# Optimization experiments

Hardware: AMD Instinct MI355X
Metric: run time of the kernel (lower is better)

The kernel has to match this reference:

```python
"""Hybrid decoder layer (Hymba-style parallel head groups) with two causal token mixers.

Each layer is a single mixer sub-layer with sandwich RMSNorm and adaLN conditioning:
  shift, scale, gate = split(W_ada silu(c) + b_ada)
  h   = RMSNorm_pre(x) * (1 + scale) + shift
  P   = h @ W_in   (one combined projection, columns partitioned among head groups)
  gMLP groups  : u * (tril(W_s) LN(v) + b) within 128-position chunks, times silu(gate_g)
  retention    : multi-scale decayed retention (chunkwise recurrent), GroupNorm, times silu(gate_r)
  y   = RMSNorm_post(concat(gmlp, retention) @ W_out)
  x  <- x + gate * y

Inputs : x (BATCH, SEQ, D_MODEL) f32, c (BATCH, D_MODEL) f32, positions (BATCH, SEQ) int32,
         per-layer parameters stacked along a leading DEPTH axis.
Output : (BATCH, SEQ, D_MODEL).
"""
import jax, jax.numpy as jnp
from jax import lax
import numpy as np

D_MODEL = 1024
BATCH = 16
SEQ = 2048
DEPTH = 1

CHUNK = 128
MIX_WIDTH = D_MODEL
GMLP_WIDTH = MIX_WIDTH // 2
GMLP_GROUP_DIM = 128
N_GMLP_GROUPS = GMLP_WIDTH // GMLP_GROUP_DIM
RET_WIDTH = MIX_WIDTH - GMLP_WIDTH
RET_HEAD_DIM = 128
N_RET_HEADS = RET_WIDTH // RET_HEAD_DIM
ROPE_THETA = 10000.0
EPS = 1e-6
PROJ_SIZES = [GMLP_WIDTH, GMLP_WIDTH, GMLP_WIDTH, RET_WIDTH, RET_WIDTH, RET_WIDTH, RET_WIDTH]
PROJ_WIDTH = sum(PROJ_SIZES)
PROJ_SPLITS = [int(i) for i in np.cumsum(PROJ_SIZES)[:-1]]


def rmsnorm(x, g):
    xf = x.astype(jnp.float32)
    y = xf * lax.rsqrt(jnp.mean(xf * xf, axis=-1, keepdims=True) + EPS)
    return (y * g.astype(jnp.float32)).astype(x.dtype)


def group_layernorm(x, g):
    xf = x.astype(jnp.float32)
    mu = jnp.mean(xf, axis=-1, keepdims=True)
    var = jnp.mean(jnp.square(xf - mu), axis=-1, keepdims=True)
    return ((xf - mu) * lax.rsqrt(var + EPS) * g.astype(jnp.float32)).astype(x.dtype)


def rotary(x, positions):
    half = x.shape[-1] // 2
    inv_freq = 1.0 / (ROPE_THETA ** (jnp.arange(half, dtype=jnp.float32) / half))
    ang = positions.astype(jnp.float32)[..., None] * inv_freq
    cos = jnp.cos(ang)[:, :, None, :].astype(x.dtype)
    sin = jnp.sin(ang)[:, :, None, :].astype(x.dtype)
    x1, x2 = x[..., :half], x[..., half:]
    return jnp.concatenate([x1 * cos - x2 * sin, x2 * cos + x1 * sin], axis=-1)


def gmlp_branch(u, v, gate, ln_g, w_s, b_s):
    B, S, _ = u.shape
    nc = S // CHUNK
    v = v.reshape(B, nc, CHUNK, N_GMLP_GROUPS, GMLP_GROUP_DIM)
    v = group_layernorm(v, ln_g.reshape(N_GMLP_GROUPS, GMLP_GROUP_DIM))
    causal = jnp.tril(jnp.ones((CHUNK, CHUNK), dtype=w_s.dtype))
    ws = w_s * causal[None]
    mixed = jnp.einsum('gts,bnsgd->bntgd', ws, v) + b_s.T[None, None, :, :, None]
    out = u.reshape(B, nc, CHUNK, N_GMLP_GROUPS, GMLP_GROUP_DIM) * mixed
    return out.reshape(B, S, GMLP_WIDTH) * jax.nn.silu(gate)


def retention_branch(q, k, v, gate, positions, gn_g):
    B, S, _ = q.shape
    nc = S // CHUNK
    H, Dh = N_RET_HEADS, RET_HEAD_DIM
    q = rotary(q.reshape(B, S, H, Dh), positions)
    k = rotary(k.reshape(B, S, H, Dh), positions) * (Dh ** -0.5)
    v = v.reshape(B, S, H, Dh)
    q = q.reshape(B, nc, CHUNK, H, Dh)
    k = k.reshape(B, nc, CHUNK, H, Dh)
    v = v.reshape(B, nc, CHUNK, H, Dh)

    log_gamma = jnp.log(1.0 - 2.0 ** (-5.0 - jnp.arange(H, dtype=jnp.float32)))
    idx = jnp.arange(CHUNK, dtype=jnp.float32)
    diff = idx[:, None] - idx[None, :]
    decay_mask = jnp.where(diff[None] >= 0,
                           jnp.exp(jnp.maximum(diff, 0.0)[None] * log_gamma[:, None, None]),
                           0.0)

    scores = jnp.einsum('bnqhd,bnkhd->bnhqk', q, k) * decay_mask[None, None]
    intra = jnp.einsum('bnhqk,bnkhe->bnqhe', scores, v)

    k_decay = jnp.exp((CHUNK - 1.0 - idx)[:, None] * log_gamma[None, :])
    kv_chunk = jnp.einsum('bnkhd,bnkhe,kh->bnhde', k, v, k_decay)
    chunk_decay = jnp.exp(CHUNK * log_gamma)[None, :, None, None]

    def step(state, kv):
        return state * chunk_decay + kv, state

    init = jnp.zeros_like(kv_chunk[:, 0])
    _, states = lax.scan(step, init, jnp.moveaxis(kv_chunk, 1, 0))
    states = jnp.moveaxis(states, 0, 1)

    q_decay = jnp.exp((idx + 1.0)[:, None] * log_gamma[None, :])
    cross = jnp.einsum('bnqhd,bnhde,qh->bnqhe', q, states, q_decay)

    o = (intra + cross).reshape(B, S, H, Dh)
    o = group_layernorm(o, gn_g.reshape(H, Dh)).astype(gate.dtype)
    return o.reshape(B, S, RET_WIDTH) * jax.nn.silu(gate)


def hybrid_layer(x, c, positions, w_ada, b_ada, g_pre, w_in, gmlp_ln_g, gmlp_ws, gmlp_bs,
                 ret_gn_g, w_out, g_post):
    mod = jnp.einsum('bd,de->be', jax.nn.silu(c), w_ada) + b_ada
    shift, scale, gate = jnp.split(mod, 3, axis=-1)
    h = rmsnorm(x, g_pre) * (1.0 + scale[:, None, :]) + shift[:, None, :]
    proj = jnp.einsum('bsd,de->bse', h, w_in)
    gu, gv, gg, rq, rk, rv, rg = jnp.split(proj, PROJ_SPLITS, axis=-1)
    y_gmlp = gmlp_branch(gu, gv, gg, gmlp_ln_g, gmlp_ws, gmlp_bs)
    y_ret = retention_branch(rq, rk, rv, rg, positions, ret_gn_g)
    y = jnp.concatenate([y_gmlp, y_ret], axis=-1)
    y = rmsnorm(jnp.einsum('bsm,md->bsd', y, w_out), g_post)
    return x + gate[:, None, :] * y


def setup_inputs(seed: int = 0) -> dict:
    key = jax.random.key(seed)
    ks = jax.random.split(key, 14)
    f32 = jnp.float32
    x = jax.random.normal(ks[0], (BATCH, SEQ, D_MODEL), f32)
    c = jax.random.normal(ks[1], (BATCH, D_MODEL), f32)
    positions = jnp.broadcast_to(jnp.arange(SEQ, dtype=jnp.int32)[None, :], (BATCH, SEQ))
    w_ada = jax.random.normal(ks[2], (DEPTH, D_MODEL, 3 * D_MODEL), f32) * (0.5 * D_MODEL ** -0.5)
    b_ada = jax.random.normal(ks[3], (DEPTH, 3 * D_MODEL), f32) * 0.02
    g_pre = 1.0 + 0.02 * jax.random.normal(ks[4], (DEPTH, D_MODEL), f32)
    w_in = jax.random.normal(ks[5], (DEPTH, D_MODEL, PROJ_WIDTH), f32) * (D_MODEL ** -0.5)
    gmlp_ln_g = 1.0 + 0.02 * jax.random.normal(ks[6], (DEPTH, GMLP_WIDTH), f32)
    gmlp_ws = jax.random.normal(ks[7], (DEPTH, N_GMLP_GROUPS, CHUNK, CHUNK), f32) * (CHUNK ** -0.5)
    gmlp_bs = 1.0 + 0.02 * jax.random.normal(ks[8], (DEPTH, N_GMLP_GROUPS, CHUNK), f32)
    ret_gn_g = 1.0 + 0.02 * jax.random.normal(ks[9], (DEPTH, RET_WIDTH), f32)
    w_out = jax.random.normal(ks[10], (DEPTH, MIX_WIDTH, D_MODEL), f32) * (MIX_WIDTH ** -0.5)
    g_post = 1.0 + 0.02 * jax.random.normal(ks[11], (DEPTH, D_MODEL), f32)
    return {"x": x, "c": c, "positions": positions, "w_ada": w_ada, "b_ada": b_ada,
            "g_pre": g_pre, "w_in": w_in, "gmlp_ln_g": gmlp_ln_g, "gmlp_ws": gmlp_ws,
            "gmlp_bs": gmlp_bs, "ret_gn_g": ret_gn_g, "w_out": w_out, "g_post": g_post}


def reference(x, c, positions, w_ada, b_ada, g_pre, w_in, gmlp_ln_g, gmlp_ws, gmlp_bs,
              ret_gn_g, w_out, g_post):
    for layer in range(DEPTH):
        x = hybrid_layer(x, c, positions, w_ada[layer], b_ada[layer], g_pre[layer], w_in[layer],
                         gmlp_ln_g[layer], gmlp_ws[layer], gmlp_bs[layer], ret_gn_g[layer],
                         w_out[layer], g_post[layer])
    return x
```

## Files before the change

kernel.hip:

```cpp
#include <hip/hip_runtime.h>
#include <stdint.h>
#include <stdio.h>

typedef __attribute__((ext_vector_type(8))) short bf16x8;
typedef __attribute__((ext_vector_type(4))) float f32x4;
typedef unsigned short u16;
#define DEVFN __device__ __forceinline__
#define NTHREADS 512
#define LAS __attribute__((address_space(3)))

#define OFF_BAR    0ull
#define OFF_MOD    16384ull
#define OFF_WINF   262144ull
#define OFF_WOUTF  7602176ull
#define OFF_WS     9699328ull
#define OFF_H      16777216ull
#define OFF_Y      83886080ull
#define OFF_QD     150994944ull
#define OFF_SG     184549376ull
#define OFF_INTRA  218103808ull
#define OFF_KV     285212672ull
#define OFF_ST     OFF_KV
#define OFF_TAB    385875968ull
#define OFF_Z      (OFF_H + 33554432ull)

#define SM_SMALL   139264
#define SM_BARW    147456
#define SM_TOTAL   (147456 + 16)

struct P {
    const float* x; const float* c; const int* pos; const float* w_ada; const float* b_ada; const float* g_pre;
    const float* w_in; const float* ln_g; const float* gws; const float* gbs; const float* gn_g; const float* w_out;
    const float* g_post; float* out; char* ws;
    int ph_lo, ph_hi;
};

typedef __attribute__((ext_vector_type(2))) __bf16 bf2_t;
DEVFN u16 f2bf(float f) { return __builtin_bit_cast(u16, (__bf16)f); }
DEVFN float bf2f(u16 h) { return __uint_as_float(((uint32_t)h) << 16); }
DEVFN uint32_t pack2(float a, float b) { bf2_t v = {(__bf16)a, (__bf16)b}; return __builtin_bit_cast(uint32_t, v); }
DEVFN void lds_barrier() { asm volatile("s_waitcnt lgkmcnt(0)\n\ts_barrier" ::: "memory"); }
DEVFN uint2 pack4(float a, float b, float c, float d) { uint2 r; r.x = pack2(a, b); r.y = pack2(c, d); return r; }
DEVFN float silu(float x) { return x * __builtin_amdgcn_rcpf(1.0f + __expf(-x)); }
template <int CTRL> DEVFN float dppf(float v) { return __int_as_float(__builtin_amdgcn_update_dpp(0, __float_as_int(v), CTRL, 0xF, 0xF, true)); }
DEVFN float red16(float v) { v += dppf<0x128>(v); v += dppf<0x124>(v); v += dppf<0x4E>(v); v += dppf<0xB1>(v); return v; }
DEVFN float red4(float v) { v += dppf<0x4E>(v); v += dppf<0xB1>(v); return v; }
DEVFN float swap2(float v) { return dppf<0x4E>(v); }
DEVFN float swap1(float v) { return __int_as_float(__builtin_amdgcn_update_dpp(0, __float_as_int(v), 0xB1, 0xF, 0xF, true)); }
DEVFN uint32_t pair_pack(float a, float b, int odd) {
    const float recv = swap1(odd ? a : b);
    return odd ? pack2(recv, b) : pack2(a, recv);
}
DEVFN int swz(int row, int chunk) { return row * 256 + ((chunk ^ (row & 15)) << 4); }
DEVFN bf16x8 frag(const char* base, int tile, int ks, int fr, int fq) {
    return *(const bf16x8*)(base + swz(tile * 16 + fr, ks * 4 + fq));
}
DEVFN f32x4 mfma16(bf16x8 a, bf16x8 b, f32x4 c) { return __builtin_amdgcn_mfma_f32_16x16x32_bf16(a, b, c, 0, 0, 0); }

#define XB_TMO      128
#define XB_XCNT(j)  (256  + 64 * (j))
#define XB_XSUB(j)  (1280 + 64 * (j))
#define XB_XGEN(j)  (2304 + 64 * (j))
#define XB_TOP      3328
#define XB_TOPGEN   3392
#define XCD_BAR_WORDS 3456
#define XB_SPIN_CAP (1u << 22)
DEVFN unsigned xb_ld(unsigned* p) { return __hip_atomic_load(p, __ATOMIC_RELAXED, __HIP_MEMORY_SCOPE_AGENT); }
DEVFN unsigned xb_add(unsigned* p, unsigned v) { return __hip_atomic_fetch_add(p, v, __ATOMIC_RELAXED, __HIP_MEMORY_SCOPE_AGENT); }
DEVFN unsigned xb_xcc_id() { return (unsigned)__builtin_amdgcn_s_getreg((3 << 11) | 20) & 0xFu; }
#define XB_SPIN(cond, bar) do { unsigned _sp = 0; while (cond) { __builtin_amdgcn_s_sleep(1); \
    if ((++_sp & 255u) == 0u) { if (xb_ld(&(bar)[XB_TMO])) break; if (_sp > XB_SPIN_CAP) { atomicAdd(&(bar)[XB_TMO], 1u); break; } } } } while (0)
struct XcdBarrier { unsigned* bar; unsigned x; volatile LAS unsigned* st; };
DEVFN XcdBarrier xcd_barrier_post(unsigned* bar, volatile LAS unsigned* st) {
    XcdBarrier b; b.bar = bar; b.x = xb_xcc_id(); b.st = st;
    if (threadIdx.x == 0) (void)xb_add(&bar[XB_XCNT(b.x)], 1u);
    return b;
}
DEVFN void xcd_barrier_complete(unsigned* bar, unsigned x, unsigned& nloc, unsigned& nx) {
    const unsigned G = gridDim.x * gridDim.y * gridDim.z;
    unsigned sum, cnt, mine, sp = 0u;
    for (;;) {
        sum = 0u; cnt = 0u; mine = 0u;
#pragma unroll
        for (unsigned j = 0; j < 16; ++j) { const unsigned c = xb_ld(&bar[XB_XCNT(j)]); sum += c; cnt += (c > 0u) ? 1u : 0u; mine = (j == x) ? c : mine; }
        if (sum == G) break;
        __builtin_amdgcn_s_sleep(1);
        if ((++sp & 255u) == 0u) { if (xb_ld(&bar[XB_TMO])) break; if (sp > XB_SPIN_CAP) { atomicAdd(&bar[XB_TMO], 1u); break; } }
    }
    nloc = mine > 0u ? mine : 1u; nx = cnt > 0u ? cnt : 1u;
}
DEVFN void xcd_barrier(const XcdBarrier& b) {
    asm volatile("s_waitcnt vmcnt(0)" ::: "memory");
    __syncthreads();
    if (threadIdx.x == 0) {
        unsigned* bar = b.bar;
        __builtin_amdgcn_s_waitcnt(0);
        unsigned nloc = b.st[0], nx = b.st[1];
        if (nloc == 0u) { xcd_barrier_complete(bar, b.x, nloc, nx); b.st[0] = nloc; b.st[1] = nx; }
        const unsigned old = xb_add(&bar[XB_XSUB(b.x)], 1u);
        const unsigned gen = old / nloc;
        if (old + 1u == (gen + 1u) * nloc) {
            __builtin_amdgcn_fence(__ATOMIC_RELEASE, "agent");
            asm volatile("s_waitcnt vmcnt(0)" ::: "memory");
            const unsigned og = xb_add(&bar[XB_TOP], 1u);
            const unsigned tg = og / nx;
            if (og + 1u == (tg + 1u) * nx) xb_add(&bar[XB_TOPGEN], 1u);
            else XB_SPIN(xb_ld(&bar[XB_TOPGEN]) == tg, bar);
            __builtin_amdgcn_fence(__ATOMIC_ACQUIRE, "agent");
            xb_add(&bar[XB_XGEN(b.x)], 1u);
            asm volatile("s_waitcnt vmcnt(0)" ::: "memory");
        } else {
            XB_SPIN(xb_ld(&bar[XB_XGEN(b.x)]) == gen, bar);
            __builtin_amdgcn_fence(__ATOMIC_ACQUIRE, "agent");
            asm volatile("s_waitcnt vmcnt(0)" ::: "memory");
        }
    }
    __syncthreads();
}

DEVFN int proj_feature(int j, int w, int nt, int c) {
    if (j < 4) return nt * 512 + j * 128 + w * 16 + c;
    const int hh = j - 4;
    if (nt < 2) return (c < 8 ? 1536 : 2048) + hh * 128 + nt * 64 + w * 8 + (c & 7);
    if (nt == 2) return 2560 + hh * 128 + w * 16 + c;
    return 3072 + hh * 128 + w * 16 + c;
}

DEVFN void phase0(const P& p, char* smem, int bid, int nb) {
    const int tid = threadIdx.x, lane = tid & 63, w = __builtin_amdgcn_readfirstlane(tid >> 6);
    const int N_MOD = 768, N_WIN = 0, N_WOUT = 0, N_WS = 16;
    const int NITEMS = N_MOD + N_WIN + N_WOUT + N_WS;
    for (int it = bid; it < NITEMS; it += nb) {
        if (it < N_MOD) {
            float* sc = (float*)smem;
            float* red = (float*)(smem + 65536);
            const int cg = it >> 3, ksp = it & 7, e0 = cg * 32, d0 = ksp * 128;
            lds_barrier();
            for (int i = tid; i < 2048; i += NTHREADS) sc[i] = silu(p.c[(i >> 7) * 1024 + d0 + (i & 127)]);
            lds_barrier();
            const int col = tid & 31, kg = tid >> 5;
            float wv[8];
#pragma unroll
            for (int q = 0; q < 8; ++q) wv[q] = p.w_ada[(size_t)(d0 + kg * 8 + q) * 3072 + e0 + col];
            float acc[16];
#pragma unroll
            for (int b = 0; b < 16; ++b) {
                float a = 0.f;
#pragma unroll
                for (int q = 0; q < 8; ++q) a += sc[b * 128 + kg * 8 + q] * wv[q];
                acc[b] = a;
            }
#pragma unroll
            for (int b = 0; b < 16; ++b) red[(kg * 16 + b) * 32 + col] = acc[b];
            lds_barrier();
            {
                const int b = tid >> 5;
                float s = (ksp == 0) ? p.b_ada[e0 + col] : 0.f;
#pragma unroll
                for (int k = 0; k < 16; ++k) s += red[(k * 16 + b) * 32 + col];
                atomicAdd((float*)(p.ws + OFF_MOD) + b * 3072 + e0 + col, s);
            }
        } else {
            const int base = (it - N_MOD - N_WIN - N_WOUT) * 4096 + tid * 8;
            const int t = (base >> 7) & 127, s0 = base & 127;
            float v[8];
#pragma unroll
            for (int q = 0; q < 8; ++q) v[q] = (s0 + q <= t) ? p.gws[base + q] : 0.f;
            uint4 o; o.x = pack2(v[0], v[1]); o.y = pack2(v[2], v[3]); o.z = pack2(v[4], v[5]); o.w = pack2(v[6], v[7]);
            *(uint4*)((u16*)(p.ws + OFF_WS) + base) = o;
        }
    }
    {
        const int TW = nb * 8, gw = bid * 8 + w;
#pragma unroll 1
        for (int f0 = gw; f0 < 9216; f0 += 4 * TW) {
            float v[4][8];
            const float* srcp[4]; int strd[4];
#pragma unroll
            for (int u = 0; u < 4; ++u) {
                const int F = f0 + u * TW;
                const int k0 = (lane >> 4) * 8;
                if (F < 7168) {
                    int j, ww, ks, nt;
                    if (F < 3072) { j = F / 768; int rem = F % 768; ww = rem / 96; int r2 = rem % 96; ks = r2 / 3; nt = r2 % 3; }
                    else { int f2 = F - 3072; j = 4 + f2 / 1024; int rem = f2 % 1024; ww = rem / 128; int r2 = rem % 128; ks = r2 / 4; nt = r2 % 4; }
                    srcp[u] = p.w_in + (size_t)(ks * 32 + k0) * 3584 + proj_feature(j, ww, nt, lane & 15); strd[u] = 3584;
                } else {
                    const int G = (F < 9216 ? F : 9215) - 7168;
                    const int nt = G & 3, ks = (G >> 2) & 31, hw = G >> 7;
                    srcp[u] = p.w_out + (size_t)(ks * 32 + k0) * 1024 + hw * 64 + nt * 16 + (lane & 15); strd[u] = 1024;
                }
            }
#pragma unroll
            for (int u = 0; u < 4; ++u)
#pragma unroll
                for (int q = 0; q < 8; ++q) v[u][q] = srcp[u][(size_t)q * strd[u]];
#pragma unroll
            for (int u = 0; u < 4; ++u) {
                const int F = f0 + u * TW;
                uint4 o; o.x = pack2(v[u][0], v[u][1]); o.y = pack2(v[u][2], v[u][3]); o.z = pack2(v[u][4], v[u][5]); o.w = pack2(v[u][6], v[u][7]);
                if (F < 7168) ((uint4*)(p.ws + OFF_WINF))[(size_t)F * 64 + lane] = o;
                else if (F < 9216) ((uint4*)(p.ws + OFF_WOUTF))[(size_t)(F - 7168) * 64 + lane] = o;
            }
        }
    }
}

DEVFN void phase1(const P& p, int bid, int nb) {
    const int tid = threadIdx.x, lane = tid & 63, w = __builtin_amdgcn_readfirstlane(tid >> 6);
    const float* mod = (const float*)(p.ws + OFF_MOD);
    u16* H = (u16*)(p.ws + OFF_H);
    for (int rg = bid * 8 + w; rg < 2048; rg += nb * 8) {
        const int b = rg >> 7;

        float gs[16], sh[16];
#pragma unroll
        for (int i = 0; i < 4; ++i) {
            const int col = (i * 64 + lane) * 4;
            const float4 g = *(const float4*)(p.g_pre + col);
            const float4 s = *(const float4*)(mod + b * 3072 + 1024 + col);
            const float4 t = *(const float4*)(mod + b * 3072 + col);
            gs[i * 4 + 0] = g.x * (1.f + s.x); gs[i * 4 + 1] = g.y * (1.f + s.y); gs[i * 4 + 2] = g.z * (1.f + s.z); gs[i * 4 + 3] = g.w * (1.f + s.w);
            sh[i * 4 + 0] = t.x; sh[i * 4 + 1] = t.y; sh[i * 4 + 2] = t.z; sh[i * 4 + 3] = t.w;
        }
#pragma unroll 4
        for (int r = 0; r < 16; ++r) {
            const size_t row = (size_t)rg * 16 + r;
            const float4* xr = (const float4*)(p.x + row * 1024);
            float4 v[4];
#pragma unroll
            for (int i = 0; i < 4; ++i) v[i] = xr[i * 64 + lane];
            float ss = 0.f;
#pragma unroll
            for (int i = 0; i < 4; ++i) ss += v[i].x * v[i].x + v[i].y * v[i].y + v[i].z * v[i].z + v[i].w * v[i].w;
            ss = red16(ss); ss += __shfl_xor(ss, 16); ss += __shfl_xor(ss, 32);
            const float rs = rsqrtf(ss * (1.0f / 1024.0f) + 1e-6f);
#pragma unroll
            for (int i = 0; i < 4; ++i) {
                const uint2 o = pack4(v[i].x * rs * gs[i * 4 + 0] + sh[i * 4 + 0], v[i].y * rs * gs[i * 4 + 1] + sh[i * 4 + 1],
                                      v[i].z * rs * gs[i * 4 + 2] + sh[i * 4 + 2], v[i].w * rs * gs[i * 4 + 3] + sh[i * 4 + 3]);
                *(uint2*)(H + row * 1024 + (i * 64 + lane) * 4) = o;
            }
        }
    }
}

template <int NT>
DEVFN void gemm_step(const char* An, const char* Bn, const unsigned avo, const unsigned bvo, char* smem, const int cur, const int aw,
                     const int foff0, const int foff1, f32x4 (&acc)[8][NT], const bf16x8 (&bc)[2][NT], bf16x8 (&bn)[2][NT],
                     const uint4& w0, const uint4& w1, uint4& l0, uint4& l1) {
    {
        bf16x8 x0 = *(const bf16x8*)(smem + cur + foff0), x1 = *(const bf16x8*)(smem + cur + 2048 + foff0);
#pragma unroll
        for (int g = 0; g < 8; ++g) {
            const int ss = g >> 2, m0 = (g & 3) * 2;
            bf16x8 y0 = x0, y1 = x1;
            if (g < 7) {
                const int gn = g + 1, fo = (gn >> 2) ? foff1 : foff0, mn = (gn & 3) * 2;
                y0 = *(const bf16x8*)(smem + cur + mn * 2048 + fo);
                y1 = *(const bf16x8*)(smem + cur + (mn + 1) * 2048 + fo);
            }
            if (g == 0) l0 = *(const uint4*)(An + avo);
            if (g == 1) l1 = *(const uint4*)(An + (avo + 131072u));
            if (g < 2 * NT) bn[g / NT][g % NT] = *(const bf16x8*)(Bn + (bvo + (unsigned)(g * 1024)));
            __builtin_amdgcn_sched_barrier(0);
#pragma unroll
            for (int nt = 0; nt < NT; ++nt) {
                acc[m0][nt] = mfma16(x0, bc[ss][nt], acc[m0][nt]);
                acc[m0 + 1][nt] = mfma16(x1, bc[ss][nt], acc[m0 + 1][nt]);
            }
            x0 = y0; x1 = y1;
        }
    }
    __builtin_amdgcn_sched_barrier(0);
    *(uint4*)(smem + (cur ^ 16384) + aw) = w0;
    *(uint4*)(smem + (cur ^ 16384) + aw + 8192) = w1;
    lds_barrier();
}

template <int NT, bool PF = false>
DEVFN void gemm_core(const u16* __restrict__ A, const bf16x8* __restrict__ Bf, char* smem, f32x4 (&acc)[8][NT], const char* pf = nullptr) {
    int tid_ = threadIdx.x; asm volatile("" : "+v"(tid_));
    const int tid = tid_ & 511, lane = tid & 63;
    const int fr = lane & 15, fq = lane >> 4;
    const int ar = tid >> 3, ac = tid & 7;
    const char* Ab = (const char*)A;
    const char* Bb = (const char*)Bf;
    const unsigned avo = (unsigned)(ar * 2048 + ac * 16);
    const unsigned bvo = (unsigned)(lane * 16);
    const int aw = ar * 128 + ((ac ^ (ar & 7)) << 4);
    const int foff0 = fr * 128 + (((0 + fq) ^ (fr & 7)) << 4);
    const int foff1 = fr * 128 + (((4 + fq) ^ (fr & 7)) << 4);
#pragma unroll
    for (int mt = 0; mt < 8; ++mt)
#pragma unroll
        for (int nt = 0; nt < NT; ++nt) acc[mt][nt] = (f32x4){0.f, 0.f, 0.f, 0.f};
    uint4 ra0, ra1, rb0, rb1;
    {
        const uint4 a0 = *(const uint4*)(Ab + avo), a1 = *(const uint4*)(Ab + (avo + 131072u));
        rb0 = *(const uint4*)(Ab + 128 + avo); rb1 = *(const uint4*)(Ab + 128 + (avo + 131072u));
        *(uint4*)(smem + aw) = a0;
        *(uint4*)(smem + aw + 8192) = a1;
    }
    bf16x8 b0[2][NT], b1[2][NT];
#pragma unroll
    for (int ss = 0; ss < 2; ++ss)
#pragma unroll
        for (int nt = 0; nt < NT; ++nt) b0[ss][nt] = *(const bf16x8*)(Bb + (bvo + (unsigned)((ss * NT + nt) * 1024)));
    lds_barrier();
    const unsigned pfo = (unsigned)(((tid >> 6) * 64 + lane) * 64);
    float pfv = 0.f;
#pragma unroll 1
    for (int k2 = 0; k2 < 8; ++k2) {
        if (PF) {
            asm volatile("" :: "v"(pfv));
            const float t0 = *(const float*)(pf + (pfo + (unsigned)(k2 * 65536)));
            const float t1 = *(const float*)(pf + (pfo + (unsigned)(k2 * 65536 + 32768)));
            pfv = t0 + t1;
        }
        const int n1 = 2 * k2 + 1;
        const int n2 = k2 < 7 ? 2 * k2 + 2 : 15;
        const int n3 = k2 < 7 ? 2 * k2 + 3 : 15;
        gemm_step<NT>(Ab + n2 * 128, Bb + n1 * (2 * NT * 1024), avo, bvo, smem, 0, aw, foff0, foff1, acc, b0, b1, rb0, rb1, ra0, ra1);
        gemm_step<NT>(Ab + n3 * 128, Bb + n2 * (2 * NT * 1024), avo, bvo, smem, 16384, aw, foff0, foff1, acc, b1, b0, ra0, ra1, rb0, rb1);
    }
    if (PF) asm volatile("" :: "v"(pfv));
}

#define G_VS   0
#define G_VLT  69632
#define G_WS   102400
#define G_Y    0
DEVFN void item_gmlp(const P& p, char* smem, int chunk, int g) {
    int tid_ = threadIdx.x; asm volatile("" : "+v"(tid_)); const int tid = tid_ & 511, lane = tid & 63, w = __builtin_amdgcn_readfirstlane(tid >> 6), fr = lane & 15, fq = lane >> 4;
    float* stats = (float*)(smem + SM_SMALL);
    float* bsv = (float*)(smem + SM_SMALL + 1024);
    if (tid < 128) bsv[tid] = p.gbs[g * 128 + tid];
    f32x4 acc[8][3];
    const u16* A = (const u16*)(p.ws + OFF_H) + (size_t)chunk * 128 * 1024;
    const bf16x8* Bf = (const bf16x8*)(p.ws + OFF_WINF) + ((size_t)g * 768 + w * 96) * 64;
    gemm_core<3>(A, Bf, smem, acc);
    const int d = w * 16 + fr;
    {
        float* VS = (float*)(smem + G_VS);
#pragma unroll
        for (int mt = 0; mt < 8; ++mt)
#pragma unroll
            for (int r = 0; r < 4; ++r) VS[(mt * 16 + fq * 4 + r) * 132 + d] = acc[mt][1][r];
        const uint4* wsg = (const uint4*)((const u16*)(p.ws + OFF_WS) + g * 16384);
#pragma unroll
        for (int i = 0; i < 4; ++i) {
            const int row = (tid >> 4) + 32 * i, ch = tid & 15;
            *(uint4*)(smem + G_WS + swz(row, ch)) = wsg[row * 16 + ch];
        }
    }
    lds_barrier();
    {
        const float* VS = (const float*)(smem + G_VS);
        const int row = tid >> 2, q = tid & 3;
        float v[32];
#pragma unroll
        for (int i = 0; i < 8; ++i) {
            const float4 t4 = *(const float4*)(VS + row * 132 + q * 32 + i * 4);
            v[i * 4 + 0] = t4.x; v[i * 4 + 1] = t4.y; v[i * 4 + 2] = t4.z; v[i * 4 + 3] = t4.w;
        }
        float s = 0.f;
#pragma unroll
        for (int i = 0; i < 32; ++i) s += v[i];
        s = red4(s);
        const float mean = s * (1.0f / 128.0f);
        float q2 = 0.f;
#pragma unroll
        for (int i = 0; i < 32; ++i) { const float dv = v[i] - mean; q2 += dv * dv; }
        q2 = red4(q2);
        if (q == 0) { stats[row * 2] = mean; stats[row * 2 + 1] = rsqrtf(q2 * (1.0f / 128.0f) + 1e-6f); }
    }
    lds_barrier();
    {
        const float lg = p.ln_g[g * 128 + d];
#pragma unroll
        for (int mt = 0; mt < 8; ++mt) {
            const int s0 = mt * 16 + fq * 4;
            float o[4];
#pragma unroll
            for (int r = 0; r < 4; ++r) {
                const float2 st = *(const float2*)(stats + (s0 + r) * 2);
                o[r] = (acc[mt][1][r] - st.x) * st.y * lg;
            }
            *(uint2*)(smem + G_VLT + swz(d, s0 >> 3) + (s0 & 7) * 2) = pack4(o[0], o[1], o[2], o[3]);
        }
    }
    lds_barrier();
    {
        bf16x8 bv[4];
#pragma unroll
        for (int ks = 0; ks < 4; ++ks) bv[ks] = frag(smem + G_VLT, w, ks, fr, fq);
#pragma unroll
        for (int mt = 0; mt < 8; ++mt) {
            f32x4 m = (f32x4){0.f, 0.f, 0.f, 0.f};
#pragma unroll
            for (int ks = 0; ks < 4; ++ks)
                if (ks * 32 <= mt * 16 + 15) m = mfma16(frag(smem + G_WS, mt, ks, fr, fq), bv[ks], m);
#pragma unroll
            for (int r = 0; r < 4; ++r) {
                const int t = mt * 16 + fq * 4 + r;
                const float o = acc[mt][0][r] * (m[r] + bsv[t]) * silu(acc[mt][2][r]);
                *(u16*)(smem + G_Y + t * 272 + d * 2) = f2bf(o);
            }
        }
    }
    lds_barrier();
    {
        u16* Y = (u16*)(p.ws + OFF_Y) + (size_t)chunk * 128 * 1024 + g * 128;
#pragma unroll
        for (int i = 0; i < 4; ++i) {
            const int row = (tid >> 4) + 32 * i, ch = tid & 15;
            *(uint4*)(Y + (size_t)row * 1024 + ch * 8) = *(const uint4*)(smem + G_Y + row * 272 + ch * 16);
        }
    }
    lds_barrier();
}

#define R_Q   0
#define R_K   32768
#define R_KT  65536
#define R_VT  98304
DEVFN void item_ret(const P& p, char* smem, int chunk, int hh) {
    int tid_ = threadIdx.x; asm volatile("" : "+v"(tid_)); const int tid = tid_ & 511, lane = tid & 63, w = __builtin_amdgcn_readfirstlane(tid >> 6), fr = lane & 15, fq = lane >> 4;
    float* posf = (float*)(smem + SM_SMALL);
    float* kdec = posf + 128;
    float* qdec = posf + 256;
    const float lg = __logf(1.0f - exp2f(-5.0f - (float)hh));
    if (tid < 128) {
        posf[tid] = (float)p.pos[chunk * 128 + tid];
        kdec[tid] = expf((float)(127 - tid) * lg);
        qdec[tid] = expf((float)(tid + 1) * lg);
    }
    f32x4 acc[8][4];
    const u16* A = (const u16*)(p.ws + OFF_H) + (size_t)chunk * 128 * 1024;
    const bf16x8* Bf = (const bf16x8*)(p.ws + OFF_WINF) + ((size_t)3072 + hh * 1024 + w * 128) * 64;
    gemm_core<4>(A, Bf, smem, acc);
    const size_t base = (size_t)(chunk * 4 + hh) * 16384;
    const int odd = fr & 1;
    {
        const int isk = fr >> 3, d = w * 8 + (fr & 7), de = d & ~1;
        const float scale = isk ? 0.08838834764831845f : 1.0f;
        const float invf = 1.0f / powf(10000.0f, (float)d * (1.0f / 64.0f));
        char* RX = smem + (isk ? R_K : R_Q);
        const int e = w * 16 + fr;
        char* sgb = (char*)((u16*)(p.ws + OFF_SG) + base + w * 16);
        const unsigned lo = (unsigned)((fq * 4 + odd) * 256 + (fr & ~1) * 2);
#pragma unroll
        for (int mt = 0; mt < 8; ++mt) {
            const int t0 = mt * 16 + fq * 4;
            float r1[4], r2[4];
#pragma unroll
            for (int r = 0; r < 4; ++r) {
                const float rev = (posf[t0 + r] * invf) * 0.15915494309189535f;
                const float frv = rev - floorf(rev);
                const float cs = __builtin_amdgcn_cosf(frv) * scale, sn = __builtin_amdgcn_sinf(frv) * scale;
                const float x1 = acc[mt][0][r], x2 = acc[mt][1][r];
                r1[r] = x1 * cs - x2 * sn; r2[r] = x2 * cs + x1 * sn;
            }
            if (isk) {
                const float4 kd = *(const float4*)(kdec + t0);
                *(uint2*)(smem + R_KT + swz(d, t0 >> 3) + (t0 & 7) * 2) = pack4(r1[0] * kd.x, r1[1] * kd.y, r1[2] * kd.z, r1[3] * kd.w);
                *(uint2*)(smem + R_KT + swz(d + 64, t0 >> 3) + (t0 & 7) * 2) = pack4(r2[0] * kd.x, r2[1] * kd.y, r2[2] * kd.z, r2[3] * kd.w);
            }
#pragma unroll
            for (int rp = 0; rp < 2; ++rp) {
                const int tr = t0 + rp * 2 + odd;
                *(uint32_t*)(RX + swz(tr, de >> 3) + (de & 7) * 2) = pair_pack(r1[rp * 2], r1[rp * 2 + 1], odd);
                *(uint32_t*)(RX + swz(tr, (de + 64) >> 3) + (de & 7) * 2) = pair_pack(r2[rp * 2], r2[rp * 2 + 1], odd);
            }
            *(uint2*)(smem + R_VT + swz(e, t0 >> 3) + (t0 & 7) * 2) = pack4(acc[mt][2][0], acc[mt][2][1], acc[mt][2][2], acc[mt][2][3]);
#pragma unroll
            for (int rp = 0; rp < 2; ++rp)
                *(uint32_t*)(sgb + (lo + (unsigned)(mt * 4096 + rp * 512))) = pair_pack(silu(acc[mt][3][rp * 2]), silu(acc[mt][3][rp * 2 + 1]), odd);
        }
    }
    lds_barrier();
    uint2 sreg[8];
    {
        u16* qd = (u16*)(p.ws + OFF_QD) + base;
#pragma unroll
        for (int i = 0; i < 4; ++i) {
            const int row = (tid >> 4) + 32 * i, ch = tid & 15;
            const uint4 v = *(const uint4*)(smem + R_Q + swz(row, ch));
            const float f = qdec[row];
            uint4 o;
            o.x = pack2(bf2f((u16)(v.x & 0xffff)) * f, bf2f((u16)(v.x >> 16)) * f);
            o.y = pack2(bf2f((u16)(v.y & 0xffff)) * f, bf2f((u16)(v.y >> 16)) * f);
            o.z = pack2(bf2f((u16)(v.z & 0xffff)) * f, bf2f((u16)(v.z >> 16)) * f);
            o.w = pack2(bf2f((u16)(v.w & 0xffff)) * f, bf2f((u16)(v.w >> 16)) * f);
            *(uint4*)(qd + row * 128 + ch * 8) = o;
        }
        f32x4 kv[8], sa[8];
#pragma unroll
        for (int nt = 0; nt < 8; ++nt) { kv[nt] = (f32x4){0.f, 0.f, 0.f, 0.f}; sa[nt] = (f32x4){0.f, 0.f, 0.f, 0.f}; }
#pragma unroll
        for (int ks = 0; ks < 4; ++ks) {
            const bf16x8 av = frag(smem + R_VT, w, ks, fr, fq);
            const bf16x8 ak = frag(smem + R_K, w, ks, fr, fq);
#pragma unroll
            for (int nt = 0; nt < 8; ++nt) {
                kv[nt] = mfma16(av, frag(smem + R_KT, nt, ks, fr, fq), kv[nt]);
                if (nt >= w) sa[nt] = mfma16(ak, frag(smem + R_Q, nt, ks, fr, fq), sa[nt]);
            }
        }
        char* kvb = (char*)((u16*)(p.ws + OFF_KV) + base + w * 2048);
        const unsigned lo = (unsigned)((fq * 4 + odd) * 256 + (fr & ~1) * 2);
#pragma unroll
        for (int nt = 0; nt < 8; ++nt)
#pragma unroll
            for (int rp = 0; rp < 2; ++rp)
                *(uint32_t*)(kvb + (lo + (unsigned)(rp * 512 + nt * 32))) = pair_pack(kv[nt][rp * 2], kv[nt][rp * 2 + 1], odd);
#pragma unroll
        for (int nt = 0; nt < 8; ++nt) {
            const int t = nt * 16 + fr, s0 = w * 16 + fq * 4;
            float o[4];
#pragma unroll
            for (int r = 0; r < 4; ++r) {
                const int s = s0 + r;
                o[r] = (t >= s) ? sa[nt][r] * __expf((float)(t - s) * lg) : 0.f;
            }
            sreg[nt] = pack4(o[0], o[1], o[2], o[3]);
        }
    }
    lds_barrier();
    {
        const int s0 = w * 16 + fq * 4;
#pragma unroll
        for (int nt = 0; nt < 8; ++nt) *(uint2*)(smem + R_KT + swz(nt * 16 + fr, s0 >> 3) + (s0 & 7) * 2) = sreg[nt];
    }
    lds_barrier();
    {
        f32x4 ia[8];
#pragma unroll
        for (int nt = 0; nt < 8; ++nt) ia[nt] = (f32x4){0.f, 0.f, 0.f, 0.f};
#pragma unroll
        for (int ks = 0; ks < 4; ++ks)
            if (ks * 32 <= w * 16 + 15) {
                const bf16x8 af = frag(smem + R_KT, w, ks, fr, fq);
#pragma unroll
                for (int nt = 0; nt < 8; ++nt) ia[nt] = mfma16(af, frag(smem + R_VT, nt, ks, fr, fq), ia[nt]);
            }
        char* igb = (char*)((u16*)(p.ws + OFF_INTRA) + base + w * 2048);
        const unsigned lo = (unsigned)((fq * 4 + odd) * 256 + (fr & ~1) * 2);
#pragma unroll
        for (int nt = 0; nt < 8; ++nt)
#pragma unroll
            for (int rp = 0; rp < 2; ++rp)
                *(uint32_t*)(igb + (lo + (unsigned)(rp * 512 + nt * 32))) = pair_pack(ia[nt][rp * 2], ia[nt][rp * 2 + 1], odd);
    }
    lds_barrier();
}

DEVFN void phase2(const P& p, char* smem, int bid, int nb) {
    for (int it = bid; it < 2048; it += nb) {
        const int chunk = it & 255, i8 = it >> 8, grp = (chunk >> 3) & 1;
        const int j = (i8 >> 1) + (((i8 & 1) ^ grp) << 2);
        if (j < 4) item_gmlp(p, smem, chunk, j);
        else item_ret(p, smem, chunk, j - 4);
    }
}

DEVFN void phase3(const P& p, int bid, int nb) {
    const u16* KV = (const u16*)(p.ws + OFF_KV);
    u16* ST = (u16*)(p.ws + OFF_ST);
    for (int i = bid * NTHREADS + threadIdx.x; i < 262144; i += nb * NTHREADS) {
        const int bh = i >> 12, b = bh >> 2, h = bh & 3, off = (i & 4095) * 4;
        const float lg = __logf(1.0f - exp2f(-5.0f - (float)h));
        const float cd = expf(128.0f * lg);
        uint2 kv[15];
#pragma unroll
        for (int n = 0; n < 15; ++n) kv[n] = *(const uint2*)(KV + (size_t)((b * 16 + n) * 4 + h) * 16384 + off);
        float4 st = make_float4(0.f, 0.f, 0.f, 0.f);
#pragma unroll
        for (int n = 0; n < 16; ++n) {
            *(uint2*)(ST + (size_t)((b * 16 + n) * 4 + h) * 16384 + off) = pack4(st.x, st.y, st.z, st.w);
            if (n < 15) {
                st.x = st.x * cd + bf2f((u16)(kv[n].x & 0xffff)); st.y = st.y * cd + bf2f((u16)(kv[n].x >> 16));
                st.z = st.z * cd + bf2f((u16)(kv[n].y & 0xffff)); st.w = st.w * cd + bf2f((u16)(kv[n].y >> 16));
            }
        }
    }
}

DEVFN void phase45(const P& p, char* smem, int bid, int nb) {
    for (int chunk = bid; chunk < 256; chunk += nb) {
        int tid_ = threadIdx.x; asm volatile("" : "+v"(tid_));
        const int tid = tid_ & 511, lane = tid & 63, w = __builtin_amdgcn_readfirstlane(tid >> 6), fr = lane & 15, fq = lane >> 4;
        const int b = chunk >> 4, odd = fr & 1;
        u16* Yg = (u16*)(p.ws + OFF_Y) + (size_t)chunk * 128 * 1024;
        {
            char* igs = smem + 32768 + w * 13056;
            char* sgs = igs + 4352;
            char* ys = igs + 8704;
            const unsigned so = (unsigned)((tid >> 4) * 256 + (tid & 15) * 16);
            const unsigned wo = (unsigned)((w * 16 + (lane >> 4)) * 256 + (lane & 15) * 16);
            const unsigned qo = (unsigned)((w * 16 + fr) * 256 + fq * 16);
            uint4 stR0, stR1, stR2, stR3, igR0, igR1, igR2, igR3, sgR0, sgR1, sgR2, sgR3;
            bf16x8 qa0, qa1, qa2, qa3;
#define P4_LOADS(HB) { \
                const char* stg = p.ws + OFF_ST + (HB); const char* igg = p.ws + OFF_INTRA + (HB); const char* sgg = p.ws + OFF_SG + (HB); const char* qdg = p.ws + OFF_QD + (HB); \
                stR0 = *(const uint4*)(stg + so); stR1 = *(const uint4*)(stg + (so + 8192u)); stR2 = *(const uint4*)(stg + (so + 16384u)); stR3 = *(const uint4*)(stg + (so + 24576u)); \
                igR0 = *(const uint4*)(igg + wo); igR1 = *(const uint4*)(igg + (wo + 1024u)); igR2 = *(const uint4*)(igg + (wo + 2048u)); igR3 = *(const uint4*)(igg + (wo + 3072u)); \
                sgR0 = *(const uint4*)(sgg + wo); sgR1 = *(const uint4*)(sgg + (wo + 1024u)); sgR2 = *(const uint4*)(sgg + (wo + 2048u)); sgR3 = *(const uint4*)(sgg + (wo + 3072u)); \
                qa0 = *(const bf16x8*)(qdg + qo); qa1 = *(const bf16x8*)(qdg + (qo + 64u)); qa2 = *(const bf16x8*)(qdg + (qo + 128u)); qa3 = *(const bf16x8*)(qdg + (qo + 192u)); }
            P4_LOADS((size_t)(chunk * 4) * 32768)
#pragma unroll
            for (int hh = 0; hh < 4; ++hh) {
                {
                    const int sr = tid >> 4, sc = tid & 15, wr = lane >> 4, wc = (lane & 15) * 16;
                    *(uint4*)(smem + swz(sr, sc)) = stR0; *(uint4*)(smem + swz(sr + 32, sc)) = stR1;
                    *(uint4*)(smem + swz(sr + 64, sc)) = stR2; *(uint4*)(smem + swz(sr + 96, sc)) = stR3;
                    *(uint4*)(igs + wr * 272 + wc) = igR0; *(uint4*)(igs + (wr + 4) * 272 + wc) = igR1;
                    *(uint4*)(igs + (wr + 8) * 272 + wc) = igR2; *(uint4*)(igs + (wr + 12) * 272 + wc) = igR3;
                    *(uint4*)(sgs + wr * 272 + wc) = sgR0; *(uint4*)(sgs + (wr + 4) * 272 + wc) = sgR1;
                    *(uint4*)(sgs + (wr + 8) * 272 + wc) = sgR2; *(uint4*)(sgs + (wr + 12) * 272 + wc) = sgR3;
                }
                lds_barrier();
                bf16x8 qc[4];
                qc[0] = qa0; qc[1] = qa1; qc[2] = qa2; qc[3] = qa3;
                {
                    const int sct = hh * 512 + tid;
                    const float tv = *(const float*)((const char*)Yg + (unsigned)((sct >> 4) * 2048 + (sct & 15) * 64));
                    asm volatile("" :: "v"(tv));
                }
                P4_LOADS((size_t)(chunk * 4 + (hh < 3 ? hh + 1 : 3)) * 32768)
                f32x4 o[8];
#pragma unroll
                for (int nt = 0; nt < 8; ++nt) {
                    o[nt] = (f32x4){0.f, 0.f, 0.f, 0.f};
#pragma unroll
                    for (int ks = 0; ks < 4; ++ks) o[nt] = mfma16(qc[ks], frag(smem, nt, ks, fr, fq), o[nt]);
                }
#pragma unroll
                for (int nt = 0; nt < 8; ++nt)
#pragma unroll
                    for (int r = 0; r < 4; ++r) o[nt][r] += bf2f(*(const u16*)(igs + (fq * 4 + r) * 272 + (nt * 16 + fr) * 2));
                float gng[8];
#pragma unroll
                for (int nt = 0; nt < 8; ++nt) gng[nt] = p.gn_g[hh * 128 + nt * 16 + fr];
#pragma unroll
                for (int rp = 0; rp < 2; ++rp) {
                    float yv[2][8];
#pragma unroll
                    for (int r2 = 0; r2 < 2; ++r2) {
                        const int r = rp * 2 + r2;
                        float s = 0.f;
#pragma unroll
                        for (int nt = 0; nt < 8; ++nt) s += o[nt][r];
                        s = red16(s);
                        const float mean = s * (1.0f / 128.0f);
                        float q2 = 0.f;
#pragma unroll
                        for (int nt = 0; nt < 8; ++nt) { const float dv = o[nt][r] - mean; q2 += dv * dv; }
                        q2 = red16(q2);
                        const float rstd = rsqrtf(q2 * (1.0f / 128.0f) + 1e-6f);
#pragma unroll
                        for (int nt = 0; nt < 8; ++nt) {
                            const float gv = bf2f(*(const u16*)(sgs + (fq * 4 + r) * 272 + (nt * 16 + fr) * 2));
                            yv[r2][nt] = (o[nt][r] - mean) * rstd * gng[nt] * gv;
                        }
                    }
#pragma unroll
                    for (int nt = 0; nt < 8; ++nt)
                        *(uint32_t*)(ys + (fq * 4 + rp * 2 + odd) * 272 + (nt * 16 + (fr & ~1)) * 2) = pair_pack(yv[0][nt], yv[1][nt], odd);
                }
                asm volatile("s_waitcnt lgkmcnt(0)" ::: "memory");
                char* yo = (char*)(Yg + (size_t)(w * 16) * 1024 + 512 + hh * 128);
#pragma unroll
                for (int i = 0; i < 4; ++i) {
                    const int row = (lane >> 4) + 4 * i, ch = lane & 15;
                    *(uint4*)(yo + (unsigned)(row * 2048 + ch * 16)) = *(const uint4*)(ys + row * 272 + ch * 16);
                }
                lds_barrier();
            }
        }
        __threadfence_block();
        __syncthreads();
        float* part = (float*)(smem + SM_SMALL);
        float* rsv = (float*)(smem + 65536);
        f32x4 acc[8][4];
        char* outb = (char*)(p.out + (size_t)chunk * 128 * 1024 + w * 64);
        const char* xb = (const char*)(p.x + (size_t)chunk * 128 * 1024 + w * 64);
        const unsigned oo = (unsigned)(fq * 16384 + fr * 4);
        u16* Zg = (u16*)(p.ws + OFF_Z) + (size_t)chunk * 128 * 512;
#define ROWSQ(HF) \
        _Pragma("unroll") for (int mt = 0; mt < 8; ++mt) \
        _Pragma("unroll") for (int r = 0; r < 4; ++r) { \
            float s = 0.f; \
            _Pragma("unroll") for (int nt = 0; nt < 4; ++nt) s += acc[mt][nt][r] * acc[mt][nt][r]; \
            s = red16(s); \
            if (fr == 0) part[((HF) * 8 + w) * 128 + mt * 16 + fq * 4 + r] = s; \
        }
        {
            const bf16x8* Bf = (const bf16x8*)(p.ws + OFF_WOUTF) + ((size_t)(0 * 8 + w) * 128) * 64;
            gemm_core<4, true>(Yg, Bf, smem, acc, (const char*)(p.x + (size_t)chunk * 128 * 1024));
            ROWSQ(0)
            char* zb = (char*)(Zg + w * 64);
            const unsigned zo = (unsigned)((fq * 4 + odd) * 1024 + (fr & ~1) * 2);
#pragma unroll
            for (int mt = 0; mt < 8; ++mt) {
                char* zm = zb + mt * 16384;
#pragma unroll
                for (int nt = 0; nt < 4; ++nt)
#pragma unroll
                    for (int rp = 0; rp < 2; ++rp)
                        *(uint32_t*)(zm + (zo + (unsigned)(rp * 2048 + nt * 32))) = pair_pack(acc[mt][nt][rp * 2], acc[mt][nt][rp * 2 + 1], odd);
            }
        }
        {
            const bf16x8* Bf = (const bf16x8*)(p.ws + OFF_WOUTF) + ((size_t)(1 * 8 + w) * 128) * 64;
            gemm_core<4>(Yg, Bf, smem, acc);
            ROWSQ(1)
        }
        __syncthreads();
        if (tid < 128) {
            float s = 0.f;
#pragma unroll
            for (int k = 0; k < 16; ++k) s += part[k * 128 + tid];
            rsv[tid] = rsqrtf(s * (1.0f / 1024.0f) + 1e-6f);
        }
        lds_barrier();
        const float* gate = (const float*)(p.ws + OFF_MOD) + b * 3072 + 2048;
        {
            float gg[4];
#pragma unroll
            for (int nt = 0; nt < 4; ++nt) { const int col = 512 + w * 64 + nt * 16 + fr; gg[nt] = gate[col] * p.g_post[col]; }
            const int q = fr & 3, q1 = q & 1, q2 = q >> 1;
            const unsigned po = (unsigned)((fq * 4 + q) * 4096 + (fr & ~3) * 4);
#pragma unroll
            for (int mt = 0; mt < 8; ++mt) {
                float rs4[4];
#pragma unroll
                for (int r = 0; r < 4; ++r) rs4[r] = rsv[mt * 16 + fq * 4 + r];
                char* ob = outb + (mt * 16) * 4096 + 2048;
                const char* xr = xb + (mt * 16) * 4096 + 2048;
#pragma unroll
                for (int nt = 0; nt < 4; ++nt) {
                    float v[4];
#pragma unroll
                    for (int r = 0; r < 4; ++r) v[r] = gg[nt] * acc[mt][nt][r] * rs4[r];
                    const float ra = swap1(q1 ? v[0] : v[1]), rb = swap1(q1 ? v[2] : v[3]);
                    const float a0 = q1 ? ra : v[0], a1 = q1 ? v[1] : ra;
                    const float b0 = q1 ? rb : v[2], b1 = q1 ? v[3] : rb;
                    const float sa = swap2(q2 ? a0 : b0), sb = swap2(q2 ? a1 : b1);
                    float4 o;
                    o.x = q2 ? sa : a0; o.y = q2 ? sb : a1; o.z = q2 ? b0 : sa; o.w = q2 ? b1 : sb;
                    const float4 xv = *(const float4*)(xr + (po + (unsigned)(nt * 64)));
                    o.x += xv.x; o.y += xv.y; o.z += xv.z; o.w += xv.w;
                    *(float4*)(ob + (po + (unsigned)(nt * 64))) = o;
                }
            }
        }
        {
            const int c8 = (tid & 63) * 8, r0 = tid >> 6;
            float gq[8];
            {
                const float4 g0 = *(const float4*)(gate + c8), g1 = *(const float4*)(gate + c8 + 4);
                const float4 p0 = *(const float4*)(p.g_post + c8), p1 = *(const float4*)(p.g_post + c8 + 4);
                gq[0] = g0.x * p0.x; gq[1] = g0.y * p0.y; gq[2] = g0.z * p0.z; gq[3] = g0.w * p0.w;
                gq[4] = g1.x * p1.x; gq[5] = g1.y * p1.y; gq[6] = g1.z * p1.z; gq[7] = g1.w * p1.w;
            }
            char* ob = (char*)(p.out + (size_t)chunk * 128 * 1024);
            const char* xr = (const char*)(p.x + (size_t)chunk * 128 * 1024);
            const char* zr = (const char*)Zg;
            const unsigned vo = (unsigned)(r0 * 4096 + c8 * 4), vz = (unsigned)(r0 * 1024 + c8 * 2);
#pragma unroll 4
            for (int i = 0; i < 16; ++i) {
                const uint4 z = *(const uint4*)(zr + (vz + (unsigned)(i * 8192)));
                const float4 x0 = *(const float4*)(xr + (vo + (unsigned)(i * 32768)));
                const float4 x1 = *(const float4*)(xr + (vo + (unsigned)(i * 32768 + 16)));
                const float rs = rsv[i * 8 + r0];
                float4 o0, o1;
                o0.x = x0.x + gq[0] * bf2f((u16)(z.x & 0xffff)) * rs; o0.y = x0.y + gq[1] * bf2f((u16)(z.x >> 16)) * rs;
                o0.z = x0.z + gq[2] * bf2f((u16)(z.y & 0xffff)) * rs; o0.w = x0.w + gq[3] * bf2f((u16)(z.y >> 16)) * rs;
                o1.x = x1.x + gq[4] * bf2f((u16)(z.z & 0xffff)) * rs; o1.y = x1.y + gq[5] * bf2f((u16)(z.z >> 16)) * rs;
                o1.z = x1.z + gq[6] * bf2f((u16)(z.w & 0xffff)) * rs; o1.w = x1.w + gq[7] * bf2f((u16)(z.w >> 16)) * rs;
                *(float4*)(ob + (vo + (unsigned)(i * 32768))) = o0;
                *(float4*)(ob + (vo + (unsigned)(i * 32768 + 16))) = o1;
            }
        }
        lds_barrier();
    }
}

#ifndef N_LAUNCHES
#define N_LAUNCHES 1
#endif

#if N_LAUNCHES == 1
__global__ void __launch_bounds__(NTHREADS) fwd(P p) {
    __shared__ __attribute__((aligned(16))) char smem[SM_TOTAL];
    const int bid = blockIdx.x, nb = gridDim.x;
    if (threadIdx.x == 0) *(uint4*)(smem + SM_BARW) = make_uint4(0u, 0u, 0u, 0u);
    __syncthreads();
    XcdBarrier xb = xcd_barrier_post((unsigned*)(p.ws + OFF_BAR), (volatile LAS unsigned*)(smem + SM_BARW));
#ifndef REP0
#define REP0 1
#define REP1 1
#define REP2 1
#define REP3 1
#define REP4 1
#endif
#pragma unroll 1
    for (int i = 0; i < REP0; ++i) phase0(p, smem, bid, nb);
    xcd_barrier(xb);
#pragma unroll 1
    for (int i = 0; i < REP1; ++i) phase1(p, bid, nb);
    xcd_barrier(xb);
#pragma unroll 1
    for (int i = 0; i < REP2; ++i) phase2(p, smem, bid, nb);
    xcd_barrier(xb);
#pragma unroll 1
    for (int i = 0; i < REP3; ++i) phase3(p, bid, nb);
    xcd_barrier(xb);
#pragma unroll 1
    for (int i = 0; i < REP4; ++i) phase45(p, smem, bid, nb);
}
#else
__global__ void __launch_bounds__(NTHREADS) k_phase0(P p) { __shared__ __attribute__((aligned(16))) char smem[SM_TOTAL]; phase0(p, smem, blockIdx.x, gridDim.x); }
__global__ void __launch_bounds__(NTHREADS) k_phase1(P p) { phase1(p, blockIdx.x, gridDim.x); }
__global__ void __launch_bounds__(NTHREADS) k_phase2(P p) { __shared__ __attribute__((aligned(16))) char smem[SM_TOTAL]; phase2(p, smem, blockIdx.x, gridDim.x); }
__global__ void __launch_bounds__(NTHREADS) k_phase3(P p) { phase3(p, blockIdx.x, gridDim.x); }
__global__ void __launch_bounds__(NTHREADS) k_phase45(P p) { __shared__ __attribute__((aligned(16))) char smem[SM_TOTAL]; phase45(p, smem, blockIdx.x, gridDim.x); }
#endif

extern "C" void kernel_launch(void* const* d_in, const int* in_sizes, int n_in, void* d_out, int out_size, void* d_ws, size_t ws_size,
                              hipStream_t stream) {
    P p{};
    p.x = (const float*)d_in[0]; p.c = (const float*)d_in[1]; p.pos = (const int*)d_in[2]; p.w_ada = (const float*)d_in[3];
    p.b_ada = (const float*)d_in[4]; p.g_pre = (const float*)d_in[5]; p.w_in = (const float*)d_in[6]; p.ln_g = (const float*)d_in[7];
    p.gws = (const float*)d_in[8]; p.gbs = (const float*)d_in[9]; p.gn_g = (const float*)d_in[10]; p.w_out = (const float*)d_in[11];
    p.g_post = (const float*)d_in[12]; p.out = (float*)d_out; p.ws = (char*)d_ws;
    p.ph_lo = 0; p.ph_hi = 5;
    static int grid = 0;
    if (!grid) { int dev = 0, cus = 0; if (hipGetDevice(&dev) == hipSuccess && hipDeviceGetAttribute(&cus, hipDeviceAttributeMultiprocessorCount, dev) == hipSuccess && cus > 0) grid = cus < 256 ? cus : 256; else grid = 256; }
#if N_LAUNCHES == 1
    (void)hipMemsetAsync((char*)d_ws + OFF_BAR, 0, OFF_MOD + 16 * 3072 * 4, stream);
    void* args[] = {&p};
    hipError_t e = hipLaunchCooperativeKernel((const void*)fwd, dim3(grid), dim3(NTHREADS), args, 0, stream);
    if (e != hipSuccess) fprintf(stderr, "cooperative launch failed: %s\n", hipGetErrorString(e));
#else
    hipLaunchKernelGGL(k_phase0, dim3(grid), dim3(NTHREADS), 0, stream, p);
    hipLaunchKernelGGL(k_phase1, dim3(grid), dim3(NTHREADS), 0, stream, p);
    hipLaunchKernelGGL(k_phase2, dim3(grid), dim3(NTHREADS), 0, stream, p);
    hipLaunchKernelGGL(k_phase3, dim3(grid), dim3(NTHREADS), 0, stream, p);
    hipLaunchKernelGGL(k_phase45, dim3(grid), dim3(NTHREADS), 0, stream, p);
#endif
}
```

Baseline: 625.9 us.

## Split grid into two groups with local barriers and overlap weight conversion with phase1

With a 256-block grid, the second half of the blocks converts weights (phase0_conv) while phase1 runs, and signals completion through a counter. A spin-wait on that counter replaces the global barrier before phase2. Phase3 and the barriers around it become per-half-grid barriers, each half handling 32 batch-heads, so full-grid synchronisation is avoided there. This relies on each half's phase2 outputs being consumed only by the same half in phase3. Any mismatch in that partitioning would cause a data race.

```diff
diff --git a/kernel.hip b/kernel.hip
--- a/kernel.hip
+++ b/kernel.hip
@@ -10,7 +10,7 @@
 #define LAS __attribute__((address_space(3)))
 
 #define OFF_BAR    0ull
-#define OFF_MOD    16384ull
+#define OFF_MOD    65536ull
 #define OFF_WINF   262144ull
 #define OFF_WOUTF  7602176ull
 #define OFF_WS     9699328ull
@@ -70,14 +70,13 @@
 DEVFN unsigned xb_xcc_id() { return (unsigned)__builtin_amdgcn_s_getreg((3 << 11) | 20) & 0xFu; }
 #define XB_SPIN(cond, bar) do { unsigned _sp = 0; while (cond) { __builtin_amdgcn_s_sleep(1); \
     if ((++_sp & 255u) == 0u) { if (xb_ld(&(bar)[XB_TMO])) break; if (_sp > XB_SPIN_CAP) { atomicAdd(&(bar)[XB_TMO], 1u); break; } } } } while (0)
-struct XcdBarrier { unsigned* bar; unsigned x; volatile LAS unsigned* st; };
-DEVFN XcdBarrier xcd_barrier_post(unsigned* bar, volatile LAS unsigned* st) {
-    XcdBarrier b; b.bar = bar; b.x = xb_xcc_id(); b.st = st;
+struct XcdBarrier { unsigned* bar; unsigned x; volatile LAS unsigned* st; unsigned G; };
+DEVFN XcdBarrier xcd_barrier_post(unsigned* bar, volatile LAS unsigned* st, unsigned G) {
+    XcdBarrier b; b.bar = bar; b.x = xb_xcc_id(); b.st = st; b.G = G;
     if (threadIdx.x == 0) (void)xb_add(&bar[XB_XCNT(b.x)], 1u);
     return b;
 }
-DEVFN void xcd_barrier_complete(unsigned* bar, unsigned x, unsigned& nloc, unsigned& nx) {
-    const unsigned G = gridDim.x * gridDim.y * gridDim.z;
+DEVFN void xcd_barrier_complete(unsigned* bar, unsigned x, const unsigned G, unsigned& nloc, unsigned& nx) {
     unsigned sum, cnt, mine, sp = 0u;
     for (;;) {
         sum = 0u; cnt = 0u; mine = 0u;
@@ -96,7 +95,7 @@
         unsigned* bar = b.bar;
         __builtin_amdgcn_s_waitcnt(0);
         unsigned nloc = b.st[0], nx = b.st[1];
-        if (nloc == 0u) { xcd_barrier_complete(bar, b.x, nloc, nx); b.st[0] = nloc; b.st[1] = nx; }
+        if (nloc == 0u) { xcd_barrier_complete(bar, b.x, b.G, nloc, nx); b.st[0] = nloc; b.st[1] = nx; }
         const unsigned old = xb_add(&bar[XB_XSUB(b.x)], 1u);
         const unsigned gen = old / nloc;
         if (old + 1u == (gen + 1u) * nloc) {
@@ -170,6 +169,10 @@
             *(uint4*)((u16*)(p.ws + OFF_WS) + base) = o;
         }
     }
+}
+
+DEVFN void phase0_conv(const P& p, int bid, int nb) {
+    const int tid = threadIdx.x, lane = tid & 63, w = __builtin_amdgcn_readfirstlane(tid >> 6);
     {
         const int TW = nb * 8, gw = bid * 8 + w;
 #pragma unroll 1
@@ -565,11 +568,11 @@
     }
 }
 
-DEVFN void phase3(const P& p, int bid, int nb) {
+DEVFN void phase3(const P& p, int bid, int nb, const int bh0 = 0, const int nbh = 64) {
     const u16* KV = (const u16*)(p.ws + OFF_KV);
     u16* ST = (u16*)(p.ws + OFF_ST);
-    for (int i = bid * NTHREADS + threadIdx.x; i < 262144; i += nb * NTHREADS) {
-        const int bh = i >> 12, b = bh >> 2, h = bh & 3, off = (i & 4095) * 4;
+    for (int i = bid * NTHREADS + threadIdx.x; i < nbh * 4096; i += nb * NTHREADS) {
+        const int bh = bh0 + (i >> 12), b = bh >> 2, h = bh & 3, off = (i & 4095) * 4;
         const float lg = __logf(1.0f - exp2f(-5.0f - (float)h));
         const float cd = expf(128.0f * lg);
         uint2 kv[15];
@@ -793,36 +796,58 @@
 #endif
 
 #if N_LAUNCHES == 1
+#define XB_CONV 64
 __global__ void __launch_bounds__(NTHREADS) fwd(P p) {
     __shared__ __attribute__((aligned(16))) char smem[SM_TOTAL];
     const int bid = blockIdx.x, nb = gridDim.x;
     if (threadIdx.x == 0) *(uint4*)(smem + SM_BARW) = make_uint4(0u, 0u, 0u, 0u);
     __syncthreads();
-    XcdBarrier xb = xcd_barrier_post((unsigned*)(p.ws + OFF_BAR), (volatile LAS unsigned*)(smem + SM_BARW));
-#ifndef REP0
-#define REP0 1
-#define REP1 1
-#define REP2 1
-#define REP3 1
-#define REP4 1
-#endif
-#pragma unroll 1
-    for (int i = 0; i < REP0; ++i) phase0(p, smem, bid, nb);
-    xcd_barrier(xb);
-#pragma unroll 1
-    for (int i = 0; i < REP1; ++i) phase1(p, bid, nb);
-    xcd_barrier(xb);
-#pragma unroll 1
-    for (int i = 0; i < REP2; ++i) phase2(p, smem, bid, nb);
-    xcd_barrier(xb);
-#pragma unroll 1
-    for (int i = 0; i < REP3; ++i) phase3(p, bid, nb);
-    xcd_barrier(xb);
-#pragma unroll 1
-    for (int i = 0; i < REP4; ++i) phase45(p, smem, bid, nb);
+    unsigned* barG = (unsigned*)(p.ws + OFF_BAR);
+    XcdBarrier xb = xcd_barrier_post(barG, (volatile LAS unsigned*)(smem + SM_BARW), (unsigned)nb);
+    if (nb == 256) {
+        const int grp = bid >> 7, lb = bid & 127;
+        XcdBarrier xl = xcd_barrier_post(barG + (1 + grp) * XCD_BAR_WORDS, (volatile LAS unsigned*)(smem + SM_BARW + 8), 128u);
+        phase0(p, smem, bid, nb);
+        xcd_barrier(xb);
+        if (grp == 1) {
+            phase0_conv(p, lb, 128);
+            asm volatile("s_waitcnt vmcnt(0)" ::: "memory");
+            __syncthreads();
+            if (threadIdx.x == 0) {
+                __builtin_amdgcn_fence(__ATOMIC_RELEASE, "agent");
+                asm volatile("s_waitcnt vmcnt(0)" ::: "memory");
+                (void)xb_add(&barG[XB_CONV], 1u);
+            }
+        }
+        phase1(p, bid, nb);
+        asm volatile("s_waitcnt vmcnt(0)" ::: "memory");
+        __syncthreads();
+        if (threadIdx.x == 0) {
+            XB_SPIN(xb_ld(&barG[XB_CONV]) < 128u, barG);
+            __builtin_amdgcn_fence(__ATOMIC_ACQUIRE, "agent");
+            asm volatile("s_waitcnt vmcnt(0)" ::: "memory");
+        }
+        __syncthreads();
+        phase2(p, smem, bid, nb);
+        xcd_barrier(xl);
+        phase3(p, lb, 128, grp * 32, 32);
+        xcd_barrier(xl);
+        phase45(p, smem, bid, nb);
+    } else {
+        phase0(p, smem, bid, nb);
+        phase0_conv(p, bid, nb);
+        xcd_barrier(xb);
+        phase1(p, bid, nb);
+        xcd_barrier(xb);
+        phase2(p, smem, bid, nb);
+        xcd_barrier(xb);
+        phase3(p, bid, nb);
+        xcd_barrier(xb);
+        phase45(p, smem, bid, nb);
+    }
 }
 #else
-__global__ void __launch_bounds__(NTHREADS) k_phase0(P p) { __shared__ __attribute__((aligned(16))) char smem[SM_TOTAL]; phase0(p, smem, blockIdx.x, gridDim.x); }
+__global__ void __launch_bounds__(NTHREADS) k_phase0(P p) { __shared__ __attribute__((aligned(16))) char smem[SM_TOTAL]; phase0(p, smem, blockIdx.x, gridDim.x); phase0_conv(p, blockIdx.x, gridDim.x); }
 __global__ void __launch_bounds__(NTHREADS) k_phase1(P p) { phase1(p, blockIdx.x, gridDim.x); }
 __global__ void __launch_bounds__(NTHREADS) k_phase2(P p) { __shared__ __attribute__((aligned(16))) char smem[SM_TOTAL]; phase2(p, smem, blockIdx.x, gridDim.x); }
 __global__ void __launch_bounds__(NTHREADS) k_phase3(P p) { phase3(p, blockIdx.x, gridDim.x); }
```

Measured after the change: 615.8 us. No clear change (-1.6%).
